# Kernel tuning notes

Hardware: AMD Instinct MI355X
Metric: run time of the kernel (lower is better)

Reference implementation:

```python
import math
import jax
import jax.numpy as jnp
from jax import lax

D_MODEL = 1024
BATCH = 32
SEQ = 2048
DEPTH = 1
DEC_BATCH = 8
DEC_SEQ = 16
PAST_LEN = 4096

CHUNK = 64
Q_BLOCK = 128
DIFF_HEADS = 8
DIFF_HEAD_DIM = 64
DIFF_V_DIM = 2 * DIFF_HEAD_DIM
MLA_HEADS = 16
MLA_NOPE_DIM = 64
MLA_ROPE_DIM = 32
MLA_V_DIM = 64
MLA_Q_LORA = 256
MLA_KV_LORA = 256
D_FF = 4 * D_MODEL
NUM_BUCKETS = 32
MAX_DISTANCE = 128
ROPE_THETA = 10000.0
EPS = 1e-6
NEG_INF = -1e30

DIFF_QK_W = DIFF_HEADS * 2 * DIFF_HEAD_DIM
DIFF_V_W = DIFF_HEADS * DIFF_V_DIM
IN_COLS = 2 * DIFF_QK_W + DIFF_V_W + MLA_Q_LORA + MLA_KV_LORA + MLA_ROPE_DIM + 2 * D_MODEL


def _in_splits():
    sizes = (DIFF_QK_W, DIFF_QK_W, DIFF_V_W, MLA_Q_LORA, MLA_KV_LORA, MLA_ROPE_DIM, D_MODEL, D_MODEL)
    out, acc = [], 0
    for s in sizes[:-1]:
        acc += s
        out.append(acc)
    return tuple(out)


def _rmsnorm(x, g):
    xf = x.astype(jnp.float32)
    y = xf * lax.rsqrt(jnp.mean(xf * xf, axis=-1, keepdims=True) + EPS) * g.astype(jnp.float32)
    return y.astype(x.dtype)


def _rope(x, pos):
    r = x.shape[-1]
    half = r // 2
    inv = jnp.power(ROPE_THETA, -jnp.arange(half, dtype=jnp.float32) * 2.0 / r)
    ang = pos.astype(jnp.float32)[:, None] * inv[None, :]
    ang = ang.reshape((ang.shape[0],) + (1,) * (x.ndim - 3) + (half,))
    cos, sin = jnp.cos(ang), jnp.sin(ang)
    xf = x.astype(jnp.float32)
    x1, x2 = xf[..., :half], xf[..., half:]
    return jnp.concatenate([x1 * cos - x2 * sin, x2 * cos + x1 * sin], axis=-1).astype(x.dtype)


def _t5_bias(q_pos, k_pos, table):
    rel = k_pos[None, :] - q_pos[:, None]
    half = NUM_BUCKETS // 2
    max_exact = half // 2
    n = jnp.abs(rel)
    nf = jnp.maximum(n, max_exact).astype(jnp.float32)
    large = max_exact + (jnp.log(nf / max_exact) / math.log(MAX_DISTANCE / max_exact)
                         * (half - max_exact)).astype(jnp.int32)
    large = jnp.minimum(large, half - 1)
    bucket = jnp.where(rel > 0, half, 0) + jnp.where(n < max_exact, n, large)
    return jnp.transpose(table[bucket].astype(jnp.float32), (2, 0, 1))


def _chunk_mask(q_pos, k_pos):
    return (k_pos // CHUNK)[None, :] <= (q_pos // CHUNK)[:, None]


def _sweep_queries(fn, qs, q_pos):
    t = q_pos.shape[0]
    if t <= Q_BLOCK:
        return fn(*qs, q_pos)
    nb = t // Q_BLOCK

    def to_blocks(a):
        return jnp.moveaxis(a.reshape((a.shape[0], nb, Q_BLOCK) + a.shape[2:]), 1, 0)

    out = lax.map(lambda args: fn(*args[0], args[1]),
                  (tuple(to_blocks(a) for a in qs), q_pos.reshape(nb, Q_BLOCK)))
    out = jnp.moveaxis(out, 0, 1)
    return out.reshape((out.shape[0], t) + out.shape[3:])


def _diff_attention(q, k_all, v_all, q_pos, k_pos, rel_bias, lam, subln, lambda_init):
    b, kl = k_all.shape[0], k_all.shape[1]
    k = k_all.reshape(b, kl, DIFF_HEADS, 2, DIFF_HEAD_DIM)
    scale = DIFF_HEAD_DIM ** -0.5

    def block(qb, qp):
        s = jnp.einsum('bqhnd,bkhnd->bnhqk', qb, k).astype(jnp.float32) * scale
        s = s + _t5_bias(qp, k_pos, rel_bias)[None, None]
        s = jnp.where(_chunk_mask(qp, k_pos)[None, None, None], s, NEG_INF)
        p = jax.nn.softmax(s, axis=-1)
        a = (p[:, 0] - lam * p[:, 1]).astype(v_all.dtype)
        return jnp.einsum('bhqk,bkhe->bqhe', a, v_all)

    o = _sweep_queries(block, (q,), q_pos)
    return _rmsnorm(o, subln) * (1.0 - lambda_init)


def _mla_attention(q_lat, q_rope, ckv_all, kr_all, q_pos, k_pos):
    scale = (MLA_NOPE_DIM + MLA_ROPE_DIM) ** -0.5

    def block(ql, qr, qp):
        s = (jnp.einsum('bqhc,bkc->bhqk', ql, ckv_all)
             + jnp.einsum('bqhr,bkr->bhqk', qr, kr_all)).astype(jnp.float32) * scale
        s = jnp.where(_chunk_mask(qp, k_pos)[None, None], s, NEG_INF)
        p = jax.nn.softmax(s, axis=-1).astype(ckv_all.dtype)
        return jnp.einsum('bhqk,bkc->bqhc', p, ckv_all)

    return _sweep_queries(block, (q_lat, q_rope), q_pos)


def _layer(x, q_pos, k_pos, past, layer_idx, rel_bias, norm_mix, w_in, lam_q1, lam_k1, lam_q2, lam_k2,
           diff_subln, mla_q_norm, mla_w_uq, mla_kv_norm, mla_w_uk, mla_w_uv, w_o_diff, w_o_mla, w_out,
           norm_mlp, w_up, w_down):
    b, t, _ = x.shape
    h = _rmsnorm(x, norm_mix)
    z = jnp.einsum('btd,dc->btc', h, w_in)
    q_d, k_d, v_d, c_q, c_kv, k_r, g_d, g_m = jnp.split(z, _in_splits(), axis=-1)

    k_new = k_d.reshape(b, t, DIFF_HEADS, 2 * DIFF_HEAD_DIM)
    v_new = v_d.reshape(b, t, DIFF_HEADS, DIFF_V_DIM)
    ckv_new = _rmsnorm(c_kv, mla_kv_norm)
    kr_new = _rope(k_r, q_pos)
    if past is None:
        k_all, v_all, ckv_all, kr_all = k_new, v_new, ckv_new, kr_new
    else:
        k_all = jnp.concatenate([past[0], k_new], axis=1)
        v_all = jnp.concatenate([past[1], v_new], axis=1)
        ckv_all = jnp.concatenate([past[2], ckv_new], axis=1)
        kr_all = jnp.concatenate([past[3], kr_new], axis=1)

    lambda_init = 0.8 - 0.6 * math.exp(-0.3 * layer_idx)
    lam = (jnp.exp(jnp.sum(lam_q1.astype(jnp.float32) * lam_k1.astype(jnp.float32)))
           - jnp.exp(jnp.sum(lam_q2.astype(jnp.float32) * lam_k2.astype(jnp.float32))) + lambda_init)
    q = q_d.reshape(b, t, DIFF_HEADS, 2, DIFF_HEAD_DIM)
    diff_out = _diff_attention(q, k_all, v_all, q_pos, k_pos, rel_bias, lam, diff_subln, lambda_init)

    cq = _rmsnorm(c_q, mla_q_norm)
    qm = jnp.einsum('btc,chd->bthd', cq, mla_w_uq)
    q_nope, q_rope = qm[..., :MLA_NOPE_DIM], _rope(qm[..., MLA_NOPE_DIM:], q_pos)
    q_lat = jnp.einsum('bthd,chd->bthc', q_nope, mla_w_uk)
    o_lat = _mla_attention(q_lat, q_rope, ckv_all, kr_all, q_pos, k_pos)
    mla_out = jnp.einsum('bthc,chd->bthd', o_lat, mla_w_uv)

    o_d = jnp.einsum('bthe,hed->btd', diff_out, w_o_diff)
    o_m = jnp.einsum('bthe,hed->btd', mla_out, w_o_mla)
    merged = jax.nn.sigmoid(g_d) * o_d + jax.nn.sigmoid(g_m) * o_m
    x = x + jnp.einsum('btd,de->bte', merged, w_out)

    u = jax.nn.relu(jnp.einsum('btd,df->btf', _rmsnorm(x, norm_mlp), w_up))
    x = x + jnp.einsum('btf,fd->btd', u * u, w_down)
    return x, (k_new, v_new, ckv_new, kr_new)


def setup_inputs(seed: int = 0) -> dict:
    key = jax.random.key(seed)
    ks = jax.random.split(key, 32)

    def nrm(k, shape, scale):
        return jax.random.normal(k, shape, dtype=jnp.float32) * scale

    def gain(k, shape):
        return 1.0 + nrm(k, shape, 0.05)

    L = DEPTH
    return {
        'x_prompt': nrm(ks[0], (BATCH, SEQ, D_MODEL), 1.0),
        'x_sample': nrm(ks[1], (DEC_BATCH, DEC_SEQ, D_MODEL), 1.0),
        'cache_diff_k': nrm(ks[2], (L, DEC_BATCH, PAST_LEN, DIFF_HEADS, 2 * DIFF_HEAD_DIM), 1.0),
        'cache_diff_v': nrm(ks[3], (L, DEC_BATCH, PAST_LEN, DIFF_HEADS, DIFF_V_DIM), 1.0),
        'cache_mla_ckv': nrm(ks[4], (L, DEC_BATCH, PAST_LEN, MLA_KV_LORA), 1.0),
        'cache_mla_krope': nrm(ks[5], (L, DEC_BATCH, PAST_LEN, MLA_ROPE_DIM), 1.0),
        'rel_bias': nrm(ks[6], (NUM_BUCKETS, DIFF_HEADS), 0.5),
        'norm_mix': gain(ks[7], (L, D_MODEL)),
        'w_in': nrm(ks[8], (L, D_MODEL, IN_COLS), D_MODEL ** -0.5),
        'lam_q1': nrm(ks[9], (L, DIFF_HEAD_DIM), 0.1),
        'lam_k1': nrm(ks[10], (L, DIFF_HEAD_DIM), 0.1),
        'lam_q2': nrm(ks[11], (L, DIFF_HEAD_DIM), 0.1),
        'lam_k2': nrm(ks[12], (L, DIFF_HEAD_DIM), 0.1),
        'diff_subln': gain(ks[13], (L, DIFF_V_DIM)),
        'mla_q_norm': gain(ks[14], (L, MLA_Q_LORA)),
        'mla_w_uq': nrm(ks[15], (L, MLA_Q_LORA, MLA_HEADS, MLA_NOPE_DIM + MLA_ROPE_DIM), MLA_Q_LORA ** -0.5),
        'mla_kv_norm': gain(ks[16], (L, MLA_KV_LORA)),
        'mla_w_uk': nrm(ks[17], (L, MLA_KV_LORA, MLA_HEADS, MLA_NOPE_DIM), MLA_KV_LORA ** -0.5),
        'mla_w_uv': nrm(ks[18], (L, MLA_KV_LORA, MLA_HEADS, MLA_V_DIM), MLA_KV_LORA ** -0.5),
        'w_o_diff': nrm(ks[19], (L, DIFF_HEADS, DIFF_V_DIM, D_MODEL), DIFF_V_W ** -0.5),
        'w_o_mla': nrm(ks[20], (L, MLA_HEADS, MLA_V_DIM, D_MODEL), (MLA_HEADS * MLA_V_DIM) ** -0.5),
        'w_out': nrm(ks[21], (L, D_MODEL, D_MODEL), D_MODEL ** -0.5),
        'norm_mlp': gain(ks[22], (L, D_MODEL)),
        'w_up': nrm(ks[23], (L, D_MODEL, D_FF), D_MODEL ** -0.5),
        'w_down': nrm(ks[24], (L, D_FF, D_MODEL), D_FF ** -0.5),
        'norm_final': gain(ks[25], (D_MODEL,)),
    }


def reference(x_prompt, x_sample, cache_diff_k, cache_diff_v, cache_mla_ckv, cache_mla_krope, rel_bias,
              norm_mix, w_in, lam_q1, lam_k1, lam_q2, lam_k2, diff_subln, mla_q_norm, mla_w_uq, mla_kv_norm,
              mla_w_uk, mla_w_uv, w_o_diff, w_o_mla, w_out, norm_mlp, w_up, w_down, norm_final):
    past_len = cache_diff_k.shape[2]
    pos_p = jnp.arange(x_prompt.shape[1], dtype=jnp.int32)
    pos_s = past_len + jnp.arange(x_sample.shape[1], dtype=jnp.int32)
    kpos_s = jnp.arange(past_len + x_sample.shape[1], dtype=jnp.int32)

    xp, xs = x_prompt, x_sample
    rows_p, rows_s = [], []
    for l in range(DEPTH):
        lw = (norm_mix[l], w_in[l], lam_q1[l], lam_k1[l], lam_q2[l], lam_k2[l], diff_subln[l], mla_q_norm[l],
              mla_w_uq[l], mla_kv_norm[l], mla_w_uk[l], mla_w_uv[l], w_o_diff[l], w_o_mla[l], w_out[l],
              norm_mlp[l], w_up[l], w_down[l])
        xp, rp = _layer(xp, pos_p, pos_p, None, l, rel_bias, *lw)
        past = (cache_diff_k[l], cache_diff_v[l], cache_mla_ckv[l], cache_mla_krope[l])
        xs, rs = _layer(xs, pos_s, kpos_s, past, l, rel_bias, *lw)
        rows_p.append(rp)
        rows_s.append(rs)

    y_prompt = _rmsnorm(xp, norm_final)
    y_sample = _rmsnorm(xs, norm_final)
    new_diff_k_prompt = jnp.stack([r[0] for r in rows_p])
    new_diff_v_prompt = jnp.stack([r[1] for r in rows_p])
    new_mla_ckv_prompt = jnp.stack([r[2] for r in rows_p])
    new_mla_krope_prompt = jnp.stack([r[3] for r in rows_p])
    new_diff_k_sample = jnp.stack([r[0] for r in rows_s])
    new_diff_v_sample = jnp.stack([r[1] for r in rows_s])
    new_mla_ckv_sample = jnp.stack([r[2] for r in rows_s])
    new_mla_krope_sample = jnp.stack([r[3] for r in rows_s])
    return (y_prompt, y_sample, new_diff_k_prompt, new_diff_v_prompt, new_mla_ckv_prompt, new_mla_krope_prompt,
            new_diff_k_sample, new_diff_v_sample, new_mla_ckv_sample, new_mla_krope_sample)
```

## Files before the change

kernel.hip:

```cpp
#include <hip/hip_runtime.h>
#include <hip/hip_cooperative_groups.h>
#include <cstdio>
#include <cstdint>
namespace cg = cooperative_groups;
namespace pg8 {
#define PG8_LAS __attribute__((address_space(3)))
typedef unsigned short bf16_t;
typedef short bf16x8 __attribute__((ext_vector_type(8)));
typedef float f32x4 __attribute__((ext_vector_type(4)));
typedef unsigned u32x4 __attribute__((ext_vector_type(4)));
constexpr int BM = 256, BK = 64, HALF = 128, HTB = HALF * BK * 2  , STAGE_BYTES = 8 * HTB, NXCD = 8, WGM = 8;

__host__ __device__ __forceinline__ int lds_byte(int r, int c) { const int st = (r >> 4) * 2 + (c >> 5), rr = r & 15, cc = c & 31, ob = rr * 64 + cc * 2; return st * 1024 + (ob ^ (((ob >> 9) & 1) << 5)); }
__host__ __device__ __forceinline__ void stage_rc(int b, int& R, int& C) { const int st = b / 1024, sb = b % 1024, swz = sb ^ (((sb >> 9) & 1) << 5); R = (st >> 1) * 16 + swz / 64; C = (st & 1) * 32 + (swz % 64) / 2; }
__host__ __device__ __forceinline__ int perm32(int rho) { const int n = rho >> 4, i = rho & 15; return 8 * (i >> 2) + 4 * n + (i & 3); }

struct Unit { int pm, pn; };
struct Gemm { const bf16_t* A; const bf16_t* Bt; int M, N, K, ld; };

struct StaticOrder {
    int nM, nN, nwg, G, c;
    __host__ __device__ void init(int M, int N, int G_, int c_) { nM = M / BM; nN = N / BM; nwg = nM * nN; G = G_; c = c_; }
    __host__ __device__ bool next(int i, Unit& u) const {
        const long L = (long)i * G + c; if (L >= nwg) return false;
// ... 117 lines not shown
    if constexpr (Epi::AFTER_DRAIN) { E.fused(acc, cur, wr, wc, fr, fq, lds, wid, lane); S.done(cur); }
#undef PG8_SA
#undef PG8_SB
#undef PG8_STAGE
#undef PG8_LDA
#undef PG8_LDB
#undef PG8_MMA
#undef PG8_WAIT_V
#undef PG8_WAIT_L
#undef PG8_BAR
#undef PG8_SCHED
}
}

#define LAS __attribute__((address_space(3)))
typedef unsigned short bf16;
typedef float f32x4 __attribute__((ext_vector_type(4)));
typedef float f32x2 __attribute__((ext_vector_type(2)));
typedef float f32x16 __attribute__((ext_vector_type(16)));
typedef short bf16x8 __attribute__((ext_vector_type(8)));
typedef short s16x4 __attribute__((ext_vector_type(4)));
typedef unsigned u32x4 __attribute__((ext_vector_type(4)));
typedef unsigned u32x2 __attribute__((ext_vector_type(2)));

constexpr int DM = 1024, NB = 32, TS = 2048, SB = 8, ST = 16, PAST = 4096;
constexpr int NPG = 2;
constexpr int RG = NB * TS / NPG;
constexpr int GBATCH = NB / NPG;
constexpr int NGRP = NPG + 1;
constexpr int NIN = 5888;
constexpr float LOG2E = 1.4426950408889634f;
constexpr float EPSN = 1e-6f;
constexpr int NSPLIT = 4;
constexpr int CACHE_ROWS = SB * PAST;

constexpr size_t O_YP = 0, O_YS = 67108864, O_KDP = 67239936, O_VDP = 134348800, O_CKVP = 201457664, O_KRP = 218234880,
                 O_KDS = 220332032, O_VDS = 220463104, O_CKVS = 220594176, O_KRS = 220626944;
constexpr size_t MiB = 1u << 20;
constexpr size_t WS_TAB = 0;
constexpr size_t WS_ROPE = 8192;
constexpr size_t WS_WIN = 1 * MiB;
constexpr size_t WS_WUQ = WS_WIN + (size_t)NIN * 1024 * 2;
constexpr size_t WS_WUKV = WS_WUQ + 1536 * 256 * 2;
constexpr size_t WS_WOD = WS_WUKV + 2048 * 256 * 2;
constexpr size_t WS_WOM = WS_WOD + 2 * MiB;
constexpr size_t WS_WOUT = WS_WOM + 2 * MiB;
constexpr size_t WS_WUP = WS_WOUT + 2 * MiB;
constexpr size_t WS_WDN = WS_WUP + 8 * MiB;
constexpr size_t WS_WEND = WS_WDN + 8 * MiB;
constexpr size_t WS_SAMP = 37 * MiB;
constexpr size_t WS_PART = 44 * MiB;
constexpr size_t WS_PO_D = WS_PART, WS_PO_M = WS_PART + 8 * MiB, WS_PM = WS_PART + 12 * MiB, WS_PL = WS_PM + 131072;
constexpr size_t WS_PROMPT = 58 * MiB;
constexpr size_t GRP_BYTES_PER_ROW = 27712;
constexpr size_t WS_NEED = WS_PROMPT + (size_t)RG * GRP_BYTES_PER_ROW;
static_assert(WS_WEND <= WS_SAMP && WS_SAMP + 256 * GRP_BYTES_PER_ROW <= WS_PART && WS_PL + 131072 <= WS_PROMPT, "ws map");
constexpr size_t C_KDC = 0, C_VDC = 64 * MiB, C_KNC = 128 * MiB, C_VMC = 192 * MiB, C_CKVC = 256 * MiB, C_KRC = 272 * MiB;

struct Args { const float* in[26]; float* out; unsigned char* ws; int pad0, pad1; };

struct Grp {
    const float* x; float* y; float* okd; float* ovd; float* ockv; float* okr;
    int nvalid, ntiles, sample;
    bf16 *QD, *KD, *VD, *QN, *U, *XN, *QR, *KN, *VM, *GD, *GM, *DO, *MO, *CQ, *CKV, *KR; float* ZS;
};
__device__ __forceinline__ Grp make_grp(const Args& a, int g) {
    Grp G; unsigned char* base; size_t RC;
    if (g == 0) {
        G.x = a.in[1]; G.y = a.out + O_YS; G.okd = a.out + O_KDS; G.ovd = a.out + O_VDS; G.ockv = a.out + O_CKVS; G.okr = a.out + O_KRS;
        G.nvalid = SB * ST; G.ntiles = 1; G.sample = 1; base = a.ws + WS_SAMP; RC = 256;
    } else {
        const size_t r0 = (size_t)(g - 1) * RG;
        G.x = a.in[0] + r0 * 1024; G.y = a.out + O_YP + r0 * 1024; G.okd = a.out + O_KDP + r0 * 1024; G.ovd = a.out + O_VDP + r0 * 1024;
        G.ockv = a.out + O_CKVP + r0 * 256; G.okr = a.out + O_KRP + r0 * 32;
        G.nvalid = RG; G.ntiles = RG / 256; G.sample = 0; base = a.ws + WS_PROMPT; RC = RG;
    }
    G.QD = (bf16*)(base); G.KD = (bf16*)(base + RC * 2048); G.VD = (bf16*)(base + RC * 4096); G.QN = (bf16*)(base + RC * 6144); G.U = (bf16*)base;
    G.XN = (bf16*)(base + RC * 8192); G.QR = (bf16*)(base + RC * 10240); G.KN = (bf16*)(base + RC * 11264); G.VM = (bf16*)(base + RC * 13312);
    G.GD = (bf16*)(base + RC * 15360); G.GM = (bf16*)(base + RC * 17408); G.DO = (bf16*)(base + RC * 19456); G.MO = (bf16*)(base + RC * 21504);
    G.ZS = (float*)(base + RC * 23552); G.CQ = (bf16*)(base + RC * 26624); G.CKV = (bf16*)(base + RC * 27136); G.KR = (bf16*)(base + RC * 27648);
    return G;
}

template <int M> __device__ __forceinline__ float swz_xor(float v) { return __int_as_float(__builtin_amdgcn_ds_swizzle(__float_as_int(v), 0x1F | (M << 10))); }
__device__ __forceinline__ float half_sum32(float v) { v += swz_xor<1>(v); v += swz_xor<2>(v); v += swz_xor<4>(v); v += swz_xor<8>(v); v += swz_xor<16>(v); return v; }
__device__ __forceinline__ float wave_sum(float v) {
    v = half_sum32(v);
    auto rr = __builtin_amdgcn_permlane32_swap(__float_as_uint(v), __float_as_uint(v), false, false);
    return __uint_as_float(rr[0]) + __uint_as_float(rr[1]);
}
typedef __bf16 bf16x2_hw __attribute__((ext_vector_type(2)));
__device__ __forceinline__ unsigned pk2(float lo, float hi) { f32x2 v = {lo, hi}; bf16x2_hw b = __builtin_convertvector(v, bf16x2_hw); return __builtin_bit_cast(unsigned, b); }
__device__ __forceinline__ unsigned f2bf(float f) { return pk2(f, 0.f) & 0xffffu; }
__device__ __forceinline__ float bflo(unsigned w) { return __builtin_bit_cast(float, w << 16); }
__device__ __forceinline__ float bfhi(unsigned w) { return __builtin_bit_cast(float, w & 0xffff0000u); }
__device__ __forceinline__ void st_bf4(bf16* p, f32x4 v) { u32x2 w; w.x = pk2(v[0], v[1]); w.y = pk2(v[2], v[3]); *(u32x2*)p = w; }
__device__ __forceinline__ f32x4 ld_bf4(const bf16* p) { const u32x2 w = *(const u32x2*)p; return (f32x4){bflo(w.x), bfhi(w.x), bflo(w.y), bfhi(w.y)}; }
__device__ __forceinline__ float sigm(float x) { return 1.f / (1.f + __expf(-x)); }

#define EPI_LOOP(BODY) \
    _Pragma("unroll") for (int ai = 0; ai < 2; ++ai) _Pragma("unroll") for (int m = 0; m < 4; ++m) { const int row = u.pm * 256 + ai * 128 + wr * 64 + m * 16 + fr; const size_t rw = (size_t)row; (void)rw; \
    _Pragma("unroll") for (int bj = 0; bj < 2; ++bj) _Pragma("unroll") for (int n = 0; n < 2; ++n) { const int cl = bj * 128 + wc * 32 + n * 16 + 4 * fq; const f32x4 v = acc[ai][bj][m][n]; BODY } asm volatile("" ::: "memory"); }

#define EPI_LOOP_P(...) \
    _Pragma("unroll") for (int ai = 0; ai < 2; ++ai) _Pragma("unroll") for (int m = 0; m < 4; ++m) { const int row = u.pm * 256 + ai * 128 + wr * 64 + m * 16 + fr; const size_t rw = (size_t)row; (void)rw; \
    _Pragma("unroll") for (int bj = 0; bj < 2; ++bj) { const int cl = bj * 128 + wc * 32 + 8 * fq; const f32x4 v0 = acc[ai][bj][m][0], v1 = acc[ai][bj][m][1]; __VA_ARGS__ } asm volatile("" ::: "memory"); }
__device__ __forceinline__ void st_bf8(bf16* p, f32x4 a, f32x4 b) { u32x4 w; w.x = pk2(a[0], a[1]); w.y = pk2(a[2], a[3]); w.z = pk2(b[0], b[1]); w.w = pk2(b[2], b[3]); *(u32x4*)p = w; }
__device__ __forceinline__ void ld_bf8(const bf16* p, f32x4& a, f32x4& b) { const u32x4 w = *(const u32x4*)p; a = (f32x4){bflo(w.x), bfhi(w.x), bflo(w.y), bfhi(w.y)}; b = (f32x4){bflo(w.z), bfhi(w.z), bflo(w.w), bfhi(w.w)}; }
__device__ __forceinline__ f32x4 sigm4(f32x4 v) { return (f32x4){sigm(v[0]), sigm(v[1]), sigm(v[2]), sigm(v[3])}; }
typedef const f32x4 (&AccRef)[2][2][4][2];

struct EpiIn {
    static constexpr bool PERM = true, AFTER_DRAIN = false;
    bf16 *QD, *KD, *VD, *GD, *GM; float *ZS, *okd, *ovd; int nvalid; float qs;
    __device__ __forceinline__ void operator()(AccRef acc, const pg8::Unit& u, int wr, int wc, int fr, int fq) const {
        const int t = u.pn;
        if (t < 4) { const int c0 = t * 256; EPI_LOOP_P( st_bf8(QD + rw * 1024 + c0 + cl, v0 * qs, v1 * qs); ) }
        else if (t < 8) { const int c0 = (t - 4) * 256; EPI_LOOP_P( st_bf8(KD + rw * 1024 + c0 + cl, v0, v1); if (row < nvalid) { float* o = okd + rw * 1024 + c0 + cl; *(f32x4*)o = v0; *(f32x4*)(o + 4) = v1; } ) }
        else if (t < 12) { const int c0 = (t - 8) * 256; EPI_LOOP_P( st_bf8(VD + rw * 1024 + c0 + cl, v0, v1); if (row < nvalid) { float* o = ovd + rw * 1024 + c0 + cl; *(f32x4*)o = v0; *(f32x4*)(o + 4) = v1; } ) }
        else if (t < 15) { const int c0 = (t - 12) * 256; EPI_LOOP_P( float* o = ZS + rw * 768 + c0 + cl; *(f32x4*)o = v0; *(f32x4*)(o + 4) = v1; ) }
        else if (t < 19) { const int c0 = (t - 15) * 256; EPI_LOOP_P( st_bf8(GD + rw * 1024 + c0 + cl, sigm4(v0), sigm4(v1)); ) }
        else { const int c0 = (t - 19) * 256; EPI_LOOP_P( st_bf8(GM + rw * 1024 + c0 + cl, sigm4(v0), sigm4(v1)); ) }
    }
};
struct EpiQ {
    static constexpr bool PERM = false, AFTER_DRAIN = false;
    bf16 *QN, *QR; const float* rope; int sample; float qs;
    __device__ __forceinline__ void operator()(AccRef acc, const pg8::Unit& u, int wr, int wc, int fr, int fq) const {
        const int t = u.pn;
        if (t < 4) { const int c0 = t * 256; EPI_LOOP( st_bf4(QN + rw * 1024 + c0 + cl, v * qs); ) }
        else {
            const int c0 = (t - 4) * 256;
#pragma unroll
            for (int ai = 0; ai < 2; ++ai)
#pragma unroll
                for (int m = 0; m < 4; ++m) {
                    const int row = u.pm * 256 + ai * 128 + wr * 64 + m * 16 + fr;
                    const int pos = sample ? (PAST + (row & (ST - 1))) : (row & (TS - 1));
                    const f32x4 cs0 = *(const f32x4*)(rope + (size_t)pos * 32 + 8 * fq), cs1 = *(const f32x4*)(rope + (size_t)pos * 32 + 8 * fq + 4);
#pragma unroll
                    for (int bj = 0; bj < 2; ++bj) {
                        const f32x4 x1 = acc[ai][bj][m][0], x2 = acc[ai][bj][m][1];
                        f32x4 o1, o2;
                        o1[0] = x1[0] * cs0[0] - x2[0] * cs0[1]; o2[0] = x2[0] * cs0[0] + x1[0] * cs0[1];
                        o1[1] = x1[1] * cs0[2] - x2[1] * cs0[3]; o2[1] = x2[1] * cs0[2] + x1[1] * cs0[3];
                        o1[2] = x1[2] * cs1[0] - x2[2] * cs1[1]; o2[2] = x2[2] * cs1[0] + x1[2] * cs1[1];
                        o1[3] = x1[3] * cs1[2] - x2[3] * cs1[3]; o2[3] = x2[3] * cs1[2] + x1[3] * cs1[3];
                        bf16* p = QR + (size_t)row * 512 + c0 + bj * 128 + wc * 32 + 4 * fq;
                        st_bf4(p, o1 * qs); st_bf4(p + 16, o2 * qs);
                    }
                    asm volatile("" ::: "memory");
                }
        }
    }
};
struct EpiKV {
    static constexpr bool PERM = true, AFTER_DRAIN = false;
    bf16 *KN, *VM;
    __device__ __forceinline__ void operator()(AccRef acc, const pg8::Unit& u, int wr, int wc, int fr, int fq) const {
        const int t = u.pn; bf16* O = t < 4 ? KN : VM; const int c0 = (t & 3) * 256;
        EPI_LOOP_P( st_bf8(O + rw * 1024 + c0 + cl, v0, v1); )
    }
};
struct EpiM1 {
    static constexpr bool PERM = true, AFTER_DRAIN = false;
    const bf16* Gt; bf16* MG;
    __device__ __forceinline__ void operator()(AccRef acc, const pg8::Unit& u, int wr, int wc, int fr, int fq) const {
        const int c0 = u.pn * 256;
        EPI_LOOP_P( f32x4 g0, g1; ld_bf8(Gt + rw * 1024 + c0 + cl, g0, g1); st_bf8(MG + rw * 1024 + c0 + cl, g0 * v0, g1 * v1); )
    }
};
struct EpiM2 {
    static constexpr bool PERM = true, AFTER_DRAIN = false;
    const bf16* Gt; bf16* MG;
    __device__ __forceinline__ void operator()(AccRef acc, const pg8::Unit& u, int wr, int wc, int fr, int fq) const {
        const int c0 = u.pn * 256;
        EPI_LOOP_P( f32x4 g0, g1, o0, o1; ld_bf8(Gt + rw * 1024 + c0 + cl, g0, g1); ld_bf8(MG + rw * 1024 + c0 + cl, o0, o1); st_bf8(MG + rw * 1024 + c0 + cl, o0 + g0 * v0, o1 + g1 * v1); )
    }
};
struct EpiOut {
    static constexpr bool PERM = true, AFTER_DRAIN = false;
    const float* x; float* y; int nvalid;
    __device__ __forceinline__ void operator()(AccRef acc, const pg8::Unit& u, int wr, int wc, int fr, int fq) const {
        const int c0 = u.pn * 256;
        EPI_LOOP_P( if (row < nvalid) { const float* xb = x + rw * 1024 + c0 + cl; float* o = y + rw * 1024 + c0 + cl; const f32x4 b0 = *(const f32x4*)xb, b1 = *(const f32x4*)(xb + 4); *(f32x4*)o = b0 + v0; *(f32x4*)(o + 4) = b1 + v1; } )
    }
};
struct EpiUp {
    static constexpr bool PERM = true, AFTER_DRAIN = false;
    bf16* U;
    __device__ __forceinline__ void operator()(AccRef acc, const pg8::Unit& u, int wr, int wc, int fr, int fq) const {
        const int c0 = u.pn * 256;
        EPI_LOOP_P( f32x4 r0, r1; r0[0] = fmaxf(v0[0], 0.f); r0[1] = fmaxf(v0[1], 0.f); r0[2] = fmaxf(v0[2], 0.f); r0[3] = fmaxf(v0[3], 0.f); r1[0] = fmaxf(v1[0], 0.f); r1[1] = fmaxf(v1[1], 0.f); r1[2] = fmaxf(v1[2], 0.f); r1[3] = fmaxf(v1[3], 0.f);
                    st_bf8(U + rw * 4096 + c0 + cl, r0 * r0, r1 * r1); )
    }
};
struct EpiDown {
    static constexpr bool PERM = true, AFTER_DRAIN = false;
    float* y; int nvalid;
    __device__ __forceinline__ void operator()(AccRef acc, const pg8::Unit& u, int wr, int wc, int fr, int fq) const {
        const int c0 = u.pn * 256;
        EPI_LOOP_P( if (row < nvalid) { float* p = y + rw * 1024 + c0 + cl; const f32x4 b0 = *(const f32x4*)p, b1 = *(const f32x4*)(p + 4); *(f32x4*)p = b0 + v0; *(f32x4*)(p + 4) = b1 + v1; } )
    }
};

struct EpiDownAtomic {
    static constexpr bool PERM = true, AFTER_DRAIN = false;
    float* y; int nvalid;
    __device__ __forceinline__ void operator()(AccRef acc, const pg8::Unit& u, int wr, int wc, int fr, int fq) const {
        const int c0 = u.pn * 256;
        EPI_LOOP_P( if (row < nvalid) { float* p = y + rw * 1024 + c0 + cl;
            _Pragma("unroll") for (int e = 0; e < 4; ++e) { atomicAdd(p + e, v0[e]); atomicAdd(p + 4 + e, v1[e]); } } )
    }
};

template <class Epi>
__device__ __forceinline__ void run_gemm(LAS unsigned char* lds, const bf16* A, const bf16* Bt, int M, int N, int K, const Epi& E, const int tid_in, const int ld = 0, const int cshift = 0) {
    int Kr = K; asm volatile("" : "+s"(Kr));
    const int Gn = (int)gridDim.x; int c = (int)blockIdx.x - cshift; if (c < 0) c += Gn;
    pg8::Gemm g{A, Bt, M, N, Kr, ld ? ld : Kr}; pg8::StaticOrder S; S.init(M, N, Gn, c);
    pg8::gemm_phase<Epi, pg8::StaticOrder, true, true>(lds, g, S, E, tid_in);
}

__device__ __forceinline__ void rms_rows_bf16(const float* src, bf16* dst, const float* gain, int nvalid, int ntotal, int gw, int ngw, int lane) {
    f32x4 g[4];
#pragma unroll
    for (int j = 0; j < 4; ++j) g[j] = ((const f32x4*)gain)[lane + 64 * j];
    for (int r0 = 2 * gw; r0 < ntotal; r0 += 2 * ngw) {
        f32x4 v[2][4];
#pragma unroll
        for (int k = 0; k < 2; ++k) { const int r = r0 + k; const f32x4* xr = (const f32x4*)(src + (size_t)(r < nvalid ? r : 0) * 1024) + lane;
#pragma unroll
            for (int j = 0; j < 4; ++j) v[k][j] = xr[64 * j]; }
#pragma unroll
        for (int k = 0; k < 2; ++k) { const int r = r0 + k; if (r >= ntotal) continue;
            u32x2* o8 = (u32x2*)(dst + (size_t)r * 1024) + lane;
            float s = 0.f;
#pragma unroll
            for (int j = 0; j < 4; ++j) s += (v[k][j][0] * v[k][j][0] + v[k][j][1] * v[k][j][1]) + (v[k][j][2] * v[k][j][2] + v[k][j][3] * v[k][j][3]);
            const float rs = (r < nvalid) ? 1.0f / sqrtf(wave_sum(s) * (1.f / 1024.f) + EPSN) : 0.f;
#pragma unroll
            for (int j = 0; j < 4; ++j) { const f32x4 o = v[k][j] * rs * g[j]; o8[64 * j] = (u32x2){pk2(o[0], o[1]), pk2(o[2], o[3])}; } }
    }
}
__device__ __forceinline__ void rms_rows_f32_inplace(float* y, const float* gain, int nvalid, int gw, int ngw, int lane) {
    f32x4 g[4];
#pragma unroll
    for (int j = 0; j < 4; ++j) g[j] = ((const f32x4*)gain)[lane + 64 * j];
    for (int r0 = 2 * gw; r0 < nvalid; r0 += 2 * ngw) {
        f32x4 v[2][4];
#pragma unroll
        for (int k = 0; k < 2; ++k) { const int r = r0 + k; f32x4* xr = (f32x4*)(y + (size_t)(r < nvalid ? r : r0) * 1024) + lane;
#pragma unroll
            for (int j = 0; j < 4; ++j) v[k][j] = xr[64 * j]; }
#pragma unroll
        for (int k = 0; k < 2; ++k) { const int r = r0 + k; if (r >= nvalid) continue;
            f32x4* xr = (f32x4*)(y + (size_t)r * 1024) + lane;
            float s = 0.f;
#pragma unroll
            for (int j = 0; j < 4; ++j) s += (v[k][j][0] * v[k][j][0] + v[k][j][1] * v[k][j][1]) + (v[k][j][2] * v[k][j][2] + v[k][j][3] * v[k][j][3]);
            const float rs = 1.0f / sqrtf(wave_sum(s) * (1.f / 1024.f) + EPSN);
#pragma unroll
            for (int j = 0; j < 4; ++j) xr[64 * j] = v[k][j] * rs * g[j]; }
    }
}
__device__ __forceinline__ void phase_small(const Grp& G, const float* gq, const float* gkv, const float* rope, int gw, int ngw, int lane) {
    const int ntotal = G.ntiles * 256;
    for (int r = gw; r < ntotal; r += ngw) {
        const float* z = G.ZS + (size_t)r * 768;
        const f32x4 cq = ((const f32x4*)z)[lane], ck = ((const f32x4*)(z + 256))[lane];
        const float s1 = wave_sum((cq[0] * cq[0] + cq[1] * cq[1]) + (cq[2] * cq[2] + cq[3] * cq[3]));
        const float s2 = wave_sum((ck[0] * ck[0] + ck[1] * ck[1]) + (ck[2] * ck[2] + ck[3] * ck[3]));
        const float r1 = 1.0f / sqrtf(s1 * (1.f / 256.f) + EPSN), r2 = 1.0f / sqrtf(s2 * (1.f / 256.f) + EPSN);
        const f32x4 o1 = cq * r1 * ((const f32x4*)gq)[lane], o2 = ck * r2 * ((const f32x4*)gkv)[lane];
        ((u32x2*)(G.CQ + (size_t)r * 256))[lane] = (u32x2){pk2(o1[0], o1[1]), pk2(o1[2], o1[3])};
        ((u32x2*)(G.CKV + (size_t)r * 256))[lane] = (u32x2){pk2(o2[0], o2[1]), pk2(o2[2], o2[3])};
        if (r < G.nvalid) ((f32x4*)(G.ockv + (size_t)r * 256))[lane] = o2;
        if (lane < 16) {
            const int pos = G.sample ? (PAST + (r & (ST - 1))) : (r & (TS - 1));
            const float x1 = z[512 + lane], x2 = z[512 + 16 + lane];
            const f32x2 cs = *(const f32x2*)(rope + (size_t)pos * 32 + 2 * lane);
            const float a = x1 * cs[0] - x2 * cs[1], b = x2 * cs[0] + x1 * cs[1];
            G.KR[(size_t)r * 32 + lane] = (bf16)f2bf(a); G.KR[(size_t)r * 32 + 16 + lane] = (bf16)f2bf(b);
            if (r < G.nvalid) { G.okr[(size_t)r * 32 + lane] = a; G.okr[(size_t)r * 32 + 16 + lane] = b; }
        }
    }
}

__device__ __forceinline__ void tr_item(const float* W, int K, int N, bf16* WT, int k0, int n0, int drow0, LAS float* scr, int lane) {
#pragma unroll 8
    for (int i = 0; i < 32; ++i) { const int kk = 2 * i + (lane >> 5); scr[kk * 33 + (lane & 31)] = W[(size_t)(k0 + kk) * N + n0 + (lane & 31)]; }
    asm volatile("s_waitcnt lgkmcnt(0)" ::: "memory");
    const int c = lane & 7;
#pragma unroll
    for (int j = 0; j < 4; ++j) { const int n = (lane >> 3) + 8 * j; const LAS float* s = scr + (8 * c) * 33 + n;
        u32x4 o; o.x = pk2(s[0 * 33], s[1 * 33]); o.y = pk2(s[2 * 33], s[3 * 33]); o.z = pk2(s[4 * 33], s[5 * 33]); o.w = pk2(s[6 * 33], s[7 * 33]);
        *(u32x4*)(WT + (size_t)(drow0 + n) * K + k0 + 8 * c) = o; }
    asm volatile("s_waitcnt lgkmcnt(0)" ::: "memory");
}
__device__ __forceinline__ int map_in(int n0) {
    if (n0 < 3616) return n0;
    if (n0 < 4640) return n0 - 3616 + 3840;
    return n0 - 4640 + 4864;
}
__device__ __forceinline__ int map_uq(int n0) { const int hh = n0 / 96, d0 = n0 % 96; return d0 < 64 ? hh * 64 + d0 : 1024 + hh * 32 + (d0 - 64); }
__device__ __forceinline__ void cvt8(const float* src, bf16* dst, size_t n8, size_t gt, size_t ngt) {
    for (size_t i = gt; i < n8; i += ngt) { const f32x4 a = ((const f32x4*)src)[2 * i], b = ((const f32x4*)src)[2 * i + 1];
        ((u32x4*)dst)[i] = (u32x4){pk2(a[0], a[1]), pk2(a[2], a[3]), pk2(b[0], b[1]), pk2(b[2], b[3])}; }
}
__device__ __forceinline__ void phase_prologue(const Args& a, LAS unsigned char* lds, int gw, int ngw, int lane, int wave) {
    unsigned char* ws = a.ws;
    LAS float* scr = (LAS float*)(lds + wave * 16384);
    constexpr int I_IN = 16 * 177, I_UQ = 4 * 48, I_UK = 4 * 32, I_UV = 4 * 32, I_O = 16 * 32, I_UP = 16 * 128, I_DN = 64 * 32;
    constexpr int NITEMS = I_IN + I_UQ + I_UK + I_UV + 3 * I_O + I_UP + I_DN;
    for (int it = gw; it < NITEMS; it += ngw) {
        int r = it;
        if (r < I_IN) { const int kb = r / 177, nb = r % 177; tr_item(a.in[8], 1024, 5664, (bf16*)(ws + WS_WIN), 64 * kb, 32 * nb, map_in(32 * nb), scr, lane); continue; } r -= I_IN;
        if (r < I_UQ) { const int kb = r / 48, nb = r % 48; tr_item(a.in[15], 256, 1536, (bf16*)(ws + WS_WUQ), 64 * kb, 32 * nb, map_uq(32 * nb), scr, lane); continue; } r -= I_UQ;
        if (r < I_UK) { const int kb = r / 32, nb = r % 32; tr_item(a.in[17], 256, 1024, (bf16*)(ws + WS_WUKV), 64 * kb, 32 * nb, 32 * nb, scr, lane); continue; } r -= I_UK;
        if (r < I_UV) { const int kb = r / 32, nb = r % 32; tr_item(a.in[18], 256, 1024, (bf16*)(ws + WS_WUKV), 64 * kb, 32 * nb, 1024 + 32 * nb, scr, lane); continue; } r -= I_UV;
        if (r < I_O) { const int kb = r / 32, nb = r % 32; tr_item(a.in[19], 1024, 1024, (bf16*)(ws + WS_WOD), 64 * kb, 32 * nb, 32 * nb, scr, lane); continue; } r -= I_O;
        if (r < I_O) { const int kb = r / 32, nb = r % 32; tr_item(a.in[20], 1024, 1024, (bf16*)(ws + WS_WOM), 64 * kb, 32 * nb, 32 * nb, scr, lane); continue; } r -= I_O;
        if (r < I_O) { const int kb = r / 32, nb = r % 32; tr_item(a.in[21], 1024, 1024, (bf16*)(ws + WS_WOUT), 64 * kb, 32 * nb, 32 * nb, scr, lane); continue; } r -= I_O;
        if (r < I_UP) { const int kb = r / 128, nb = r % 128; tr_item(a.in[23], 1024, 4096, (bf16*)(ws + WS_WUP), 64 * kb, 32 * nb, 32 * nb, scr, lane); continue; } r -= I_UP;
        { const int kb = r / 32, nb = r % 32; tr_item(a.in[24], 4096, 1024, (bf16*)(ws + WS_WDN), 64 * kb, 32 * nb, 32 * nb, scr, lane); }
    }
    const size_t gt = (size_t)gw * 64 + lane, ngt = (size_t)ngw * 64;
    { u32x4* z = (u32x4*)(ws + WS_WIN + (size_t)3616 * 2048); for (size_t i = gt; i < (size_t)224 * 128; i += ngt) z[i] = (u32x4){0u, 0u, 0u, 0u}; }
    unsigned char* cb = ws + WS_PROMPT;
    cvt8(a.in[2], (bf16*)(cb + C_KDC), (size_t)CACHE_ROWS * 128, gt, ngt);
    cvt8(a.in[3], (bf16*)(cb + C_VDC), (size_t)CACHE_ROWS * 128, gt, ngt);
    cvt8(a.in[4], (bf16*)(cb + C_CKVC), (size_t)CACHE_ROWS * 32, gt, ngt);
    cvt8(a.in[5], (bf16*)(cb + C_KRC), (size_t)CACHE_ROWS * 4, gt, ngt);
    float* tab = (float*)(ws + WS_TAB);
    for (size_t i = gt; i < 8 * 192; i += ngt) {
        const int h = (int)i / 192, idx = (int)i % 192, rel = idx - 128, n = rel < 0 ? -rel : rel;
        int bucket = n;
        if (n >= 8) { int j = (31 - __clz(n * n)) - 6; bucket = 8 + j; if (bucket > 15) bucket = 15; }
        if (rel > 0) bucket += 16;
        tab[i] = (a.in[6][bucket * 8 + h] - a.in[6][15 * 8 + h]) * LOG2E;
    }
    if (gt == 0) {
        float d1 = 0.f, d2 = 0.f;
        for (int i = 0; i < 64; ++i) { d1 += a.in[9][i] * a.in[10][i]; d2 += a.in[11][i] * a.in[12][i]; }
        tab[1536] = expf(d1) - expf(d2) + 0.2f;
    }
    float* rope = (float*)(ws + WS_ROPE);
    for (size_t i = gt; i < (size_t)(PAST + ST) * 16; i += ngt) {
        const int pos = (int)(i >> 4), k = (int)(i & 15);
        const float inv = __builtin_amdgcn_exp2f(-(float)k * 0.8304820237218406f);
        const float ang = (float)pos * inv;
        const double rev = (double)ang * 0.15915494309189535;
        const float fr = (float)(rev - __builtin_rint(rev));
        rope[2 * i] = __builtin_amdgcn_cosf(fr); rope[2 * i + 1] = __builtin_amdgcn_sinf(fr);
    }
}

#ifndef ATTMASK
#define ATTMASK 15
#endif
constexpr int AL_TAB = 0, AL_WSF = 6144, AL_TILE = 8192;

__device__ __forceinline__ int crow(int r, int hi) { return (r & 3) + 8 * (r >> 2) + 4 * hi; }
__device__ __forceinline__ float xmax32(float v) { auto rr = __builtin_amdgcn_permlane32_swap(__float_as_uint(v), __float_as_uint(v), false, false); return fmaxf(__uint_as_float(rr[0]), __uint_as_float(rr[1])); }
__device__ __forceinline__ float xsum32(float v) { auto rr = __builtin_amdgcn_permlane32_swap(__float_as_uint(v), __float_as_uint(v), false, false); return __uint_as_float(rr[0]) + __uint_as_float(rr[1]); }
typedef __bf16 bf16x2_t __attribute__((ext_vector_type(2)));
__device__ __forceinline__ unsigned cvtpk(float lo, float hi) { f32x2 v = {lo, hi}; bf16x2_t b = __builtin_convertvector(v, bf16x2_t); return __builtin_bit_cast(unsigned, b); }
__device__ __forceinline__ bf16x8 pack8(float a0, float a1, float a2, float a3, float a4, float a5, float a6, float a7) {
    u32x4 w = {cvtpk(a0, a1), cvtpk(a2, a3), cvtpk(a4, a5), cvtpk(a6, a7)}; return __builtin_bit_cast(bf16x8, w);
}
typedef short v4i16_t __attribute__((ext_vector_type(4)));
__device__ __forceinline__ s16x4 vtr(const LAS unsigned char* p) { return __builtin_bit_cast(s16x4, __builtin_amdgcn_ds_read_tr16_b64_v4i16((LAS v4i16_t*)p)); }

template <int DQK, int DV> struct AttnState { bf16x8 qf[DQK / 16]; f32x16 o[DV / 32]; f32x16 negm; float m, l; };
constexpr float ATT_THR = 8.0f;

template <int DQK, int DV, bool HAS_BIAS>
// ... 418 lines not shown
        } else {
            XB_SPIN(xb_ld(&bar[XB_XGEN(b.x)]) == gen, bar);
            __builtin_amdgcn_fence(__ATOMIC_ACQUIRE, "agent");
            asm volatile("s_waitcnt vmcnt(0)" ::: "memory");
        }
    }
    __syncthreads();
}

constexpr size_t WS_BAR = 786432;
constexpr int LDS_BARST = 131072 + 512;
constexpr int LDS_PTAB = 131072;
__device__ __forceinline__ const void* lds_ptr(LAS const unsigned long long* pt, int i) {
    const unsigned long long v = pt[i];
    const unsigned lo = __builtin_amdgcn_readfirstlane((unsigned)v), hi = __builtin_amdgcn_readfirstlane((unsigned)(v >> 32));
    return (const void*)(const __attribute__((address_space(1))) void*)(((unsigned long long)hi << 32) | lo);
}
__device__ __forceinline__ Args load_args(LAS unsigned char* lds) {
    int z = 0; asm volatile("" : "+s"(z));
    LAS const unsigned long long* pt = (LAS const unsigned long long*)(lds + LDS_PTAB + z);
    Args a;
#pragma unroll
    for (int i = 0; i < 26; ++i) a.in[i] = (const float*)lds_ptr(pt, i);
    a.out = (float*)lds_ptr(pt, 26); a.ws = (unsigned char*)lds_ptr(pt, 27); a.pad0 = 0; a.pad1 = 0;
    return a;
}
#define GBAR() do { int z_ = 0; asm volatile("" : "+s"(z_)); XcdBarrier b_; b_.bar = (unsigned*)((unsigned char*)lds_ptr((LAS const unsigned long long*)(lds + LDS_PTAB + z_), 27) + WS_BAR); \
    b_.x = xb_xcc_id(); b_.st = (volatile LAS unsigned*)(lds + LDS_BARST + z_); xcd_barrier(b_, s_wave == 0 && __builtin_amdgcn_mbcnt_hi(~0u, __builtin_amdgcn_mbcnt_lo(~0u, (unsigned)z_)) == 0u); } while (0)
#define PH_BEGIN int w_ = s_wave, g_ = g; asm volatile("" : "+s"(w_), "+s"(g_)); int zz_ = 0; asm volatile("" : "+s"(zz_)); int lane_ = (int)__builtin_amdgcn_mbcnt_hi(~0u, __builtin_amdgcn_mbcnt_lo(~0u, (unsigned)zz_)); asm volatile("" : "+v"(lane_)); const int lane = lane_, wave = w_, tid_ = w_ * 64 + lane; (void)tid_; \
    const int gw = (int)blockIdx.x * 8 + wave, ngw = (int)gridDim.x * 8; const Args a = load_args(lds); unsigned char* ws = a.ws; const float* rope = (const float*)(ws + WS_ROPE); (void)rope; const Grp G = make_grp(a, g_); const int M = G.ntiles * 256; (void)lane; (void)gw; (void)ngw; (void)M;
__global__ void __launch_bounds__(512, 2) fwd_megakernel(Args ka) {
    extern __shared__ __attribute__((aligned(16))) unsigned char lds_raw[];
    LAS unsigned char* lds = (LAS unsigned char*)lds_raw;
    cg::grid_group grid = cg::this_grid();
    if (threadIdx.x == 0) {
        LAS unsigned long long* pt = (LAS unsigned long long*)(lds + LDS_PTAB);
#pragma unroll
        for (int i = 0; i < 26; ++i) pt[i] = (unsigned long long)ka.in[i];
        pt[26] = (unsigned long long)ka.out; pt[27] = (unsigned long long)ka.ws;
    }
    if (threadIdx.x == 0) { ((LAS unsigned*)(lds + LDS_BARST))[0] = 0u; ((LAS unsigned*)(lds + LDS_BARST))[1] = 0u; }
    __syncthreads();
    const int s_wave = __builtin_amdgcn_readfirstlane((int)threadIdx.x >> 6);
    (void)xcd_barrier_post((unsigned*)(ka.ws + WS_BAR), (volatile LAS unsigned*)(lds + LDS_BARST));
#if PHMASK & 1
    { const int tid = threadIdx.x, lane = tid & 63, wave = __builtin_amdgcn_readfirstlane(tid >> 6); const Args a = load_args(lds);
      phase_prologue(a, lds, (int)blockIdx.x * 8 + wave, (int)gridDim.x * 8, lane, wave); }
#endif
    if (ka.pad0 == 0x5a17) grid.sync();
    { const int g = 0; (void)g; GBAR(); }

#pragma unroll 1
    for (int g = 0; g < NGRP; ++g) {
        { PH_BEGIN rms_rows_bf16(G.x, G.XN, a.in[7], G.nvalid, M, gw, ngw, lane); }
        GBAR();
#if PHMASK & 2
        { PH_BEGIN EpiIn E{G.QD, G.KD, G.VD, G.GD, G.GM, G.ZS, G.okd, G.ovd, G.nvalid, 0.125f * LOG2E};
          run_gemm(lds, G.XN, (const bf16*)(ws + WS_WIN), M, NIN, 1024, E, tid_); }
#endif
        GBAR();
        { PH_BEGIN phase_small(G, a.in[14], a.in[16], rope, gw, ngw, lane); }
        GBAR();
#if PHMASK & 4
        { PH_BEGIN EpiQ E{G.QN, G.QR, rope, G.sample, 0.10206207261596575f * LOG2E};
          run_gemm(lds, G.CQ, (const bf16*)(ws + WS_WUQ), M, 1536, 256, E, tid_); }
#endif
#if PHMASK & 8
        { PH_BEGIN EpiKV E{G.KN, G.VM};
          run_gemm(lds, G.CKV, (const bf16*)(ws + WS_WUKV), M, 2048, 256, E, tid_); }
        if (g == 0) { PH_BEGIN EpiKV E{(bf16*)(ws + WS_PROMPT + C_KNC), (bf16*)(ws + WS_PROMPT + C_VMC)};
          run_gemm(lds, (const bf16*)(ws + WS_PROMPT + C_CKVC), (const bf16*)(ws + WS_WUKV), CACHE_ROWS, 2048, 256, E, tid_); }
#endif
        GBAR();
#if PHMASK & 16
        { PH_BEGIN phase_attention(a, G, lds, tid_); }
#endif
        GBAR();
        if (g == 0) {
            { PH_BEGIN phase_combine(G, (const float*)(ws + WS_PO_D), (const float*)(ws + WS_PO_M), (const float*)(ws + WS_PM), (const float*)(ws + WS_PL), ((const float*)(ws + WS_TAB))[1536], a.in[13], gw, ngw, lane); }
            GBAR();
        }
#if PHMASK & 32
        { PH_BEGIN EpiM1 E{G.GD, G.XN}; run_gemm(lds, G.DO, (const bf16*)(ws + WS_WOD), M, 1024, 1024, E, tid_); }
        { PH_BEGIN EpiM2 E{G.GM, G.XN}; run_gemm(lds, G.MO, (const bf16*)(ws + WS_WOM), M, 1024, 1024, E, tid_); }
#endif
        GBAR();
#if PHMASK & 64
        { PH_BEGIN EpiOut E{G.x, G.y, G.nvalid}; run_gemm(lds, G.XN, (const bf16*)(ws + WS_WOUT), M, 1024, 1024, E, tid_); }
#endif
        GBAR();
        { PH_BEGIN rms_rows_bf16(G.y, G.XN, a.in[22], G.nvalid, M, gw, ngw, lane); }
        GBAR();
#if PHMASK & 128
        { PH_BEGIN EpiUp E{G.U}; run_gemm(lds, G.XN, (const bf16*)(ws + WS_WUP), M, 4096, 1024, E, tid_); }
#endif
        GBAR();
#if PHMASK & 256
        if (g == 0) {
#pragma unroll 1
            for (int sk = 0; sk < 8; ++sk) { PH_BEGIN int s_ = sk; asm volatile("" : "+s"(s_)); EpiDownAtomic E{G.y, G.nvalid};
                run_gemm(lds, G.U + s_ * 512, (const bf16*)(ws + WS_WDN) + s_ * 512, M, 1024, 512, E, tid_, 4096, 4 * s_); }
        } else
        { PH_BEGIN EpiDown E{G.y, G.nvalid}; run_gemm(lds, G.U, (const bf16*)(ws + WS_WDN), M, 1024, 4096, E, tid_); }
#endif
        GBAR();
        { PH_BEGIN rms_rows_f32_inplace(G.y, a.in[25], G.nvalid, gw, ngw, lane); }
    }
}

extern "C" void kernel_launch(void* const* d_in, const int* in_sizes, int n_in, void* d_out, int out_size, void* d_ws, size_t ws_size, hipStream_t stream) {
    static int grid = 0;
    if (grid == 0) {
        if (n_in != 26 || ws_size < WS_NEED) { fprintf(stderr, "kernel_launch: need 26 inputs and %zu bytes of workspace; got %d, %zu\n", (size_t)WS_NEED, n_in, ws_size); grid = -1; return; }
        int dev = 0, cus = 0, per_cu = 0;
        if (hipGetDevice(&dev) != hipSuccess || hipDeviceGetAttribute(&cus, hipDeviceAttributeMultiprocessorCount, dev) != hipSuccess) { grid = -1; return; }
        if (hipFuncSetAttribute((const void*)fwd_megakernel, hipFuncAttributeMaxDynamicSharedMemorySize, LDS_BYTES) != hipSuccess) { fprintf(stderr, "kernel_launch: hipFuncSetAttribute failed\n"); grid = -1; return; }
        if (hipOccupancyMaxActiveBlocksPerMultiprocessor(&per_cu, (const void*)fwd_megakernel, 512, LDS_BYTES) != hipSuccess || per_cu < 1) { fprintf(stderr, "kernel_launch: occupancy query says %d\n", per_cu); per_cu = 1; }
        (void)hipGetLastError();
        grid = cus;
    }
    if (grid < 0) return;
    if (hipMemsetAsync((char*)d_ws + WS_BAR, 0, 16384, stream) != hipSuccess) { fprintf(stderr, "kernel_launch: memset failed\n"); return; }
    Args a{};
    for (int i = 0; i < 26; ++i) a.in[i] = (const float*)d_in[i];
    a.out = (float*)d_out; a.ws = (unsigned char*)d_ws;
    void* args[] = {&a};
    hipError_t e = hipLaunchCooperativeKernel((const void*)fwd_megakernel, dim3(grid), dim3(512), args, LDS_BYTES, stream);
    if (e != hipSuccess) fprintf(stderr, "kernel_launch: cooperative launch failed: %s (grid %d)\n", hipGetErrorString(e), grid);
}
```

Baseline: 4.672 ms.

## Fuse MLP pre-norm into out-projection epilogue and fold gain into W_up

```diff
diff --git a/kernel.hip b/kernel.hip
--- a/kernel.hip
+++ b/kernel.hip
@@ -193,7 +193,7 @@
 constexpr size_t WS_PART = 44 * MiB;
 constexpr size_t WS_PO_D = WS_PART, WS_PO_M = WS_PART + 8 * MiB, WS_PM = WS_PART + 12 * MiB, WS_PL = WS_PM + 131072;
 constexpr size_t WS_PROMPT = 58 * MiB;
-constexpr size_t GRP_BYTES_PER_ROW = 27712;
+constexpr size_t GRP_BYTES_PER_ROW = 27720;
 constexpr size_t WS_NEED = WS_PROMPT + (size_t)RG * GRP_BYTES_PER_ROW;
 static_assert(WS_WEND <= WS_SAMP && WS_SAMP + 256 * GRP_BYTES_PER_ROW <= WS_PART && WS_PL + 131072 <= WS_PROMPT, "ws map");
 constexpr size_t C_KDC = 0, C_VDC = 64 * MiB, C_KNC = 128 * MiB, C_VMC = 192 * MiB, C_CKVC = 256 * MiB, C_KRC = 272 * MiB;
@@ -203,7 +203,7 @@
 struct Grp {
     const float* x; float* y; float* okd; float* ovd; float* ockv; float* okr;
     int nvalid, ntiles, sample;
-    bf16 *QD, *KD, *VD, *QN, *U, *XN, *QR, *KN, *VM, *GD, *GM, *DO, *MO, *CQ, *CKV, *KR; float* ZS;
+    bf16 *QD, *KD, *VD, *QN, *U, *XN, *QR, *KN, *VM, *GD, *GM, *DO, *MO, *CQ, *CKV, *KR; float* ZS; float* SSQ;
 };
 __device__ __forceinline__ Grp make_grp(const Args& a, int g) {
     Grp G; unsigned char* base; size_t RC;
@@ -219,7 +219,7 @@
     G.QD = (bf16*)(base); G.KD = (bf16*)(base + RC * 2048); G.VD = (bf16*)(base + RC * 4096); G.QN = (bf16*)(base + RC * 6144); G.U = (bf16*)base;
     G.XN = (bf16*)(base + RC * 8192); G.QR = (bf16*)(base + RC * 10240); G.KN = (bf16*)(base + RC * 11264); G.VM = (bf16*)(base + RC * 13312);
     G.GD = (bf16*)(base + RC * 15360); G.GM = (bf16*)(base + RC * 17408); G.DO = (bf16*)(base + RC * 19456); G.MO = (bf16*)(base + RC * 21504);
-    G.ZS = (float*)(base + RC * 23552); G.CQ = (bf16*)(base + RC * 26624); G.CKV = (bf16*)(base + RC * 27136); G.KR = (bf16*)(base + RC * 27648);
+    G.ZS = (float*)(base + RC * 23552); G.CQ = (bf16*)(base + RC * 26624); G.CKV = (bf16*)(base + RC * 27136); G.KR = (bf16*)(base + RC * 27648); G.SSQ = (float*)(base + RC * 27712);
     return G;
 }
 
@@ -321,30 +321,59 @@
 };
 struct EpiOut {
     static constexpr bool PERM = true, AFTER_DRAIN = false;
-    const float* x; float* y; int nvalid;
+    const float* x; bf16* XB; float* SSQ; int nvalid;
     __device__ __forceinline__ void operator()(AccRef acc, const pg8::Unit& u, int wr, int wc, int fr, int fq) const {
         const int c0 = u.pn * 256;
-        EPI_LOOP_P( if (row < nvalid) { const float* xb = x + rw * 1024 + c0 + cl; float* o = y + rw * 1024 + c0 + cl; const f32x4 b0 = *(const f32x4*)xb, b1 = *(const f32x4*)(xb + 4); *(f32x4*)o = b0 + v0; *(f32x4*)(o + 4) = b1 + v1; } )
+#pragma unroll
+        for (int ai = 0; ai < 2; ++ai)
+#pragma unroll
+            for (int m = 0; m < 4; ++m) {
+                const int row = u.pm * 256 + ai * 128 + wr * 64 + m * 16 + fr; const size_t rw = (size_t)row; const bool ok = row < nvalid;
+                float s = 0.f;
+#pragma unroll
+                for (int bj = 0; bj < 2; ++bj) {
+                    const int cl = bj * 128 + wc * 32 + 8 * fq;
+                    f32x4 v0 = {0.f, 0.f, 0.f, 0.f}, v1 = {0.f, 0.f, 0.f, 0.f};
+                    if (ok) { const float* xb = x + rw * 1024 + c0 + cl; v0 = *(const f32x4*)xb + acc[ai][bj][m][0]; v1 = *(const f32x4*)(xb + 4) + acc[ai][bj][m][1]; }
+                    st_bf8(XB + rw * 1024 + c0 + cl, v0, v1);
+                    s += (v0[0] * v0[0] + v0[1] * v0[1]) + (v0[2] * v0[2] + v0[3] * v0[3]) + (v1[0] * v1[0] + v1[1] * v1[1]) + (v1[2] * v1[2] + v1[3] * v1[3]);
+                }
+                s += swz_xor<16>(s);
+                { auto rr = __builtin_amdgcn_permlane32_swap(__float_as_uint(s), __float_as_uint(s), false, false); s = __uint_as_float(rr[0]) + __uint_as_float(rr[1]); }
+                if (ok && fq == 0) atomicAdd(SSQ + row, s);
+                asm volatile("" ::: "memory");
+            }
     }
 };
 struct EpiUp {
     static constexpr bool PERM = true, AFTER_DRAIN = false;
-    bf16* U;
+    bf16* U; const float* SSQ;
     __device__ __forceinline__ void operator()(AccRef acc, const pg8::Unit& u, int wr, int wc, int fr, int fq) const {
         const int c0 = u.pn * 256;
-        EPI_LOOP_P( f32x4 r0, r1; r0[0] = fmaxf(v0[0], 0.f); r0[1] = fmaxf(v0[1], 0.f); r0[2] = fmaxf(v0[2], 0.f); r0[3] = fmaxf(v0[3], 0.f); r1[0] = fmaxf(v1[0], 0.f); r1[1] = fmaxf(v1[1], 0.f); r1[2] = fmaxf(v1[2], 0.f); r1[3] = fmaxf(v1[3], 0.f);
-                    st_bf8(U + rw * 4096 + c0 + cl, r0 * r0, r1 * r1); )
+#pragma unroll
+        for (int ai = 0; ai < 2; ++ai)
+#pragma unroll
+            for (int m = 0; m < 4; ++m) {
+                const int row = u.pm * 256 + ai * 128 + wr * 64 + m * 16 + fr; const size_t rw = (size_t)row;
+                const float rs2 = 1.0f / (SSQ[row] * (1.f / 1024.f) + EPSN);
+#pragma unroll
+                for (int bj = 0; bj < 2; ++bj) {
+                    const int cl = bj * 128 + wc * 32 + 8 * fq; const f32x4 v0 = acc[ai][bj][m][0], v1 = acc[ai][bj][m][1];
+                    f32x4 r0, r1; r0[0] = fmaxf(v0[0], 0.f); r0[1] = fmaxf(v0[1], 0.f); r0[2] = fmaxf(v0[2], 0.f); r0[3] = fmaxf(v0[3], 0.f); r1[0] = fmaxf(v1[0], 0.f); r1[1] = fmaxf(v1[1], 0.f); r1[2] = fmaxf(v1[2], 0.f); r1[3] = fmaxf(v1[3], 0.f);
+                    st_bf8(U + rw * 4096 + c0 + cl, r0 * r0 * rs2, r1 * r1 * rs2);
+                }
+                asm volatile("" ::: "memory");
+            }
     }
 };
 struct EpiDown {
     static constexpr bool PERM = true, AFTER_DRAIN = false;
-    float* y; int nvalid;
+    const bf16* XB; float* y; int nvalid;
     __device__ __forceinline__ void operator()(AccRef acc, const pg8::Unit& u, int wr, int wc, int fr, int fq) const {
         const int c0 = u.pn * 256;
-        EPI_LOOP_P( if (row < nvalid) { float* p = y + rw * 1024 + c0 + cl; const f32x4 b0 = *(const f32x4*)p, b1 = *(const f32x4*)(p + 4); *(f32x4*)p = b0 + v0; *(f32x4*)(p + 4) = b1 + v1; } )
-    }
-};
-
+        EPI_LOOP_P( if (row < nvalid) { f32x4 b0, b1; ld_bf8(XB + rw * 1024 + c0 + cl, b0, b1); float* p = y + rw * 1024 + c0 + cl; *(f32x4*)p = b0 + v0; *(f32x4*)(p + 4) = b1 + v1; } )
+    }
+};
 struct EpiDownAtomic {
     static constexpr bool PERM = true, AFTER_DRAIN = false;
     float* y; int nvalid;
@@ -363,7 +392,7 @@
     pg8::gemm_phase<Epi, pg8::StaticOrder, true, true>(lds, g, S, E, tid_in);
 }
 
-__device__ __forceinline__ void rms_rows_bf16(const float* src, bf16* dst, const float* gain, int nvalid, int ntotal, int gw, int ngw, int lane) {
+__device__ __forceinline__ void rms_rows_bf16(const float* src, bf16* dst, const float* gain, int nvalid, int ntotal, int gw, int ngw, int lane, float* ssq_zero) {
     f32x4 g[4];
 #pragma unroll
     for (int j = 0; j < 4; ++j) g[j] = ((const f32x4*)gain)[lane + 64 * j];
@@ -375,6 +404,7 @@
             for (int j = 0; j < 4; ++j) v[k][j] = xr[64 * j]; }
 #pragma unroll
         for (int k = 0; k < 2; ++k) { const int r = r0 + k; if (r >= ntotal) continue;
+            if (lane == 0) ssq_zero[r] = 0.f;
             u32x2* o8 = (u32x2*)(dst + (size_t)r * 1024) + lane;
             float s = 0.f;
 #pragma unroll
@@ -428,9 +458,9 @@
     }
 }
 
-__device__ __forceinline__ void tr_item(const float* W, int K, int N, bf16* WT, int k0, int n0, int drow0, LAS float* scr, int lane) {
+__device__ __forceinline__ void tr_item(const float* W, int K, int N, bf16* WT, int k0, int n0, int drow0, LAS float* scr, int lane, const float* kgain = nullptr) {
 #pragma unroll 8
-    for (int i = 0; i < 32; ++i) { const int kk = 2 * i + (lane >> 5); scr[kk * 33 + (lane & 31)] = W[(size_t)(k0 + kk) * N + n0 + (lane & 31)]; }
+    for (int i = 0; i < 32; ++i) { const int kk = 2 * i + (lane >> 5); const float gk = kgain ? kgain[k0 + kk] : 1.f; scr[kk * 33 + (lane & 31)] = W[(size_t)(k0 + kk) * N + n0 + (lane & 31)] * gk; }
     asm volatile("s_waitcnt lgkmcnt(0)" ::: "memory");
     const int c = lane & 7;
 #pragma unroll
@@ -463,7 +493,7 @@
         if (r < I_O) { const int kb = r / 32, nb = r % 32; tr_item(a.in[19], 1024, 1024, (bf16*)(ws + WS_WOD), 64 * kb, 32 * nb, 32 * nb, scr, lane); continue; } r -= I_O;
         if (r < I_O) { const int kb = r / 32, nb = r % 32; tr_item(a.in[20], 1024, 1024, (bf16*)(ws + WS_WOM), 64 * kb, 32 * nb, 32 * nb, scr, lane); continue; } r -= I_O;
         if (r < I_O) { const int kb = r / 32, nb = r % 32; tr_item(a.in[21], 1024, 1024, (bf16*)(ws + WS_WOUT), 64 * kb, 32 * nb, 32 * nb, scr, lane); continue; } r -= I_O;
-        if (r < I_UP) { const int kb = r / 128, nb = r % 128; tr_item(a.in[23], 1024, 4096, (bf16*)(ws + WS_WUP), 64 * kb, 32 * nb, 32 * nb, scr, lane); continue; } r -= I_UP;
+        if (r < I_UP) { const int kb = r / 128, nb = r % 128; tr_item(a.in[23], 1024, 4096, (bf16*)(ws + WS_WUP), 64 * kb, 32 * nb, 32 * nb, scr, lane, a.in[22]); continue; } r -= I_UP;
         { const int kb = r / 32, nb = r % 32; tr_item(a.in[24], 4096, 1024, (bf16*)(ws + WS_WDN), 64 * kb, 32 * nb, 32 * nb, scr, lane); }
     }
     const size_t gt = (size_t)gw * 64 + lane, ngt = (size_t)ngw * 64;
@@ -988,7 +1018,7 @@
 
 #pragma unroll 1
     for (int g = 0; g < NGRP; ++g) {
-        { PH_BEGIN rms_rows_bf16(G.x, G.XN, a.in[7], G.nvalid, M, gw, ngw, lane); }
+        { PH_BEGIN rms_rows_bf16(G.x, G.XN, a.in[7], G.nvalid, M, gw, ngw, lane, G.SSQ); }
         GBAR();
 #if PHMASK & 2
         { PH_BEGIN EpiIn E{G.QD, G.KD, G.VD, G.GD, G.GM, G.ZS, G.okd, G.ovd, G.nvalid, 0.125f * LOG2E};
@@ -1022,13 +1052,12 @@
 #endif
         GBAR();
 #if PHMASK & 64
-        { PH_BEGIN EpiOut E{G.x, G.y, G.nvalid}; run_gemm(lds, G.XN, (const bf16*)(ws + WS_WOUT), M, 1024, 1024, E, tid_); }
-#endif
-        GBAR();
-        { PH_BEGIN rms_rows_bf16(G.y, G.XN, a.in[22], G.nvalid, M, gw, ngw, lane); }
+        { PH_BEGIN EpiOut E{G.x, G.GD, G.SSQ, G.nvalid}; run_gemm(lds, G.XN, (const bf16*)(ws + WS_WOUT), M, 1024, 1024, E, tid_); }
+#endif
         GBAR();
 #if PHMASK & 128
-        { PH_BEGIN EpiUp E{G.U}; run_gemm(lds, G.XN, (const bf16*)(ws + WS_WUP), M, 4096, 1024, E, tid_); }
+        { PH_BEGIN EpiUp E{G.U, G.SSQ}; run_gemm(lds, G.GD, (const bf16*)(ws + WS_WUP), M, 4096, 1024, E, tid_);
+          if (g == 0) { for (int i = tid_ + (int)blockIdx.x * 512; i < G.nvalid * 1024; i += (int)gridDim.x * 512) G.y[i] = bflo((unsigned)G.GD[i]); } }
 #endif
         GBAR();
 #if PHMASK & 256
@@ -1037,7 +1066,7 @@
             for (int sk = 0; sk < 8; ++sk) { PH_BEGIN int s_ = sk; asm volatile("" : "+s"(s_)); EpiDownAtomic E{G.y, G.nvalid};
                 run_gemm(lds, G.U + s_ * 512, (const bf16*)(ws + WS_WDN) + s_ * 512, M, 1024, 512, E, tid_, 4096, 4 * s_); }
         } else
-        { PH_BEGIN EpiDown E{G.y, G.nvalid}; run_gemm(lds, G.U, (const bf16*)(ws + WS_WDN), M, 1024, 4096, E, tid_); }
+        { PH_BEGIN EpiDown E{G.GD, G.y, G.nvalid}; run_gemm(lds, G.U, (const bf16*)(ws + WS_WDN), M, 1024, 4096, E, tid_); }
 #endif
         GBAR();
         { PH_BEGIN rms_rows_f32_inplace(G.y, a.in[25], G.nvalid, gw, ngw, lane); }
```

Result: no change. 4.614 ms (-1.3%).
